# Kernel optimization log

Hardware: AMD Instinct MI355X
Metric: run time of the kernel (lower is better)

Reference implementation:

```python
import jax, jax.numpy as jnp
from jax import lax

D_MODEL = 1024
BATCH = 8
SEQ = 2048
DEPTH = 2
DEC_BATCH = 32
DEC_SEQ = 8
PAST_LEN = 8192

HEAD_DIM = 64
POOL_WIDTH = D_MODEL // 4
POOL_WINDOWS = (2, 4, 8, 16)
POOL_GROUP = POOL_WIDTH // len(POOL_WINDOWS)
POOL_HIST = max(POOL_WINDOWS) - 1
ATTN_WIDTH = 3 * D_MODEL // 8
DIL_PAIRS = ((128, 1), (512, 4), (2048, 16))
N_DIL = len(DIL_PAIRS)
ATTN_HEADS = ATTN_WIDTH // HEAD_DIM
HEADS_PER_DIL = ATTN_HEADS // N_DIL
ATTN_OUT = HEADS_PER_DIL * HEAD_DIM
CONV_WIDTH = D_MODEL - POOL_WIDTH - ATTN_WIDTH
CONV_K = 3
ROPE_DIM = HEAD_DIM // 4
ROPE_THETA = 500000.0
D_FF = 4 * D_MODEL
IN_COLS = POOL_WIDTH + 3 * ATTN_WIDTH + 3 * CONV_WIDTH
MIX_OUT = POOL_WIDTH + ATTN_OUT + CONV_WIDTH
EPS = 1e-6
NEG_INF = -1e30


def rmsnorm(x, g):
    xf = x.astype(jnp.float32)
    y = xf * lax.rsqrt(jnp.mean(xf * xf, axis=-1, keepdims=True) + EPS)
    return (y * g.astype(jnp.float32)).astype(x.dtype)


def partial_rope(x, pos):
    half = ROPE_DIM // 2
    inv = jnp.power(jnp.float32(ROPE_THETA), -jnp.arange(half, dtype=jnp.float32) / half)
    ang = pos.astype(jnp.float32)[:, None] * inv[None, :]
    cos = jnp.cos(ang)[:, None, :]
    sin = jnp.sin(ang)[:, None, :]
    xf = x.astype(jnp.float32)
    x1 = xf[..., :half]
    x2 = xf[..., half:ROPE_DIM]
    out = jnp.concatenate([x1 * cos - x2 * sin, x2 * cos + x1 * sin, xf[..., ROPE_DIM:]], axis=-1)
    return out.astype(x.dtype)


def softmax_stats(s):
    m = jnp.max(s, axis=-1, keepdims=True)
    p = jnp.exp(s - m)
    den = jnp.sum(p, axis=-1, keepdims=True)
    return p / den, (m + jnp.log(den))[..., 0]


def pool_mix(u_hist, u_new, pos, pool_w, pool_scale):
    n, t, c = u_new.shape
    u_ext = jnp.concatenate([u_hist, u_new], axis=1).astype(jnp.float32)
    cs = jnp.concatenate([jnp.zeros((n, 1, c), jnp.float32), jnp.cumsum(u_ext, axis=1)], axis=1)
    end = cs[:, POOL_HIST + 1:]
    uf = u_new.astype(jnp.float32)
    outs = []
    for j, w in enumerate(POOL_WINDOWS):
        sl = slice(j * POOL_GROUP, (j + 1) * POOL_GROUP)
        win_sum = end[..., sl] - cs[:, POOL_HIST + 1 - w:POOL_HIST + 1 - w + t, sl]
        cnt = jnp.minimum(pos + 1, w).astype(jnp.float32)[None, :, None]
        outs.append(win_sum / cnt - uf[..., sl])
    d = jnp.stack(outs, axis=2).astype(u_new.dtype)
    y = jnp.einsum("ntgc,gcd->ntgd", d, pool_w).reshape(n, t, POOL_WIDTH)
    return y * pool_scale


def conv_mix(z_hist, z_new, conv_w):
    t = z_new.shape[1]
    z_ext = jnp.concatenate([z_hist, z_new], axis=1)
    return sum(conv_w[i] * z_ext[:, i:i + t] for i in range(CONV_K))


def band_attn(q, k, v, n_back):
    n, l, h, dh = q.shape
    qb_len = n_back
    nb = -(-l // qb_len)
    lp = nb * qb_len
    pad = ((0, 0), (0, lp - l), (0, 0), (0, 0))

    def blocks(a):
        return jnp.pad(a, pad).reshape(n, nb, qb_len, h, dh)

    def with_prev(a):
        prev = jnp.concatenate([jnp.zeros_like(a[:, :1]), a[:, :-1]], axis=1)
        return jnp.concatenate([prev, a], axis=2)

    qb = blocks(q)
    kk = with_prev(blocks(k))
    vv = with_prev(blocks(v))
    s = jnp.einsum("nbqhd,nbkhd->nbhqk", qb, kk, preferred_element_type=jnp.float32) * (HEAD_DIM ** -0.5)
    qi = jnp.arange(qb_len)[:, None]
    ki = jnp.arange(2 * qb_len)[None, :]
    dist = qi + qb_len - ki
    blk = jnp.arange(nb)[:, None, None]
    valid = (dist >= 0) & (dist <= n_back) & (blk * qb_len - qb_len + ki >= 0)
    s = jnp.where(valid[None, :, None], s, NEG_INF)
    p, lse = softmax_stats(s)
    o = jnp.einsum("nbhqk,nbkhd->nbqhd", p, vv.astype(jnp.float32)).reshape(n, lp, h, dh)[:, :l]
    lse = lse.transpose(0, 1, 3, 2).reshape(n, lp, h)[:, :l]
    return o, lse


def dilated_prompt(q, k, v, window, dil):
    b, s, h, dh = q.shape
    m = s // dil

    def to_res(a):
        return a.reshape(b, m, dil, h, dh).transpose(0, 2, 1, 3, 4).reshape(b * dil, m, h, dh)

    o, lse = band_attn(to_res(q), to_res(k), to_res(v), window // dil)
    o = o.reshape(b, dil, m, h, dh).transpose(0, 2, 1, 3, 4).reshape(b, s, h, dh)
    lse = lse.reshape(b, dil, m, h).transpose(0, 2, 1, 3).reshape(b, s, h)
    return o, lse


def dilated_sample(q, k_ext, v_ext, start_pos, window, dil):
    t = q.shape[1]
    n_keys = window // dil + 1
    idx = window + jnp.arange(t)[:, None] - dil * jnp.arange(n_keys)[None, :]
    kg = k_ext[:, idx]
    vg = v_ext[:, idx]
    s = jnp.einsum("nthd,ntjhd->nthj", q, kg, preferred_element_type=jnp.float32) * (HEAD_DIM ** -0.5)
    valid = (start_pos - window + idx) >= 0
    s = jnp.where(valid[None, :, None, :], s, NEG_INF)
    p, lse = softmax_stats(s)
    o = jnp.einsum("nthj,ntjhd->nthd", p, vg.astype(jnp.float32))
    return o, lse


def trunk_layer(x, pos, is_prompt, pool_hist, conv_hist, kv_bufs,
                norm1_g, w_in, q_norm_g, k_norm_g, pool_w, pool_scale, conv_w,
                w_out, norm2_g, w_up, w_down):
    n, t, _ = x.shape
    h = rmsnorm(x, norm1_g)
    proj = jnp.einsum("ntd,dc->ntc", h, w_in)
    cuts = [POOL_WIDTH, POOL_WIDTH + ATTN_WIDTH, POOL_WIDTH + 2 * ATTN_WIDTH, POOL_WIDTH + 3 * ATTN_WIDTH,
            POOL_WIDTH + 3 * ATTN_WIDTH + CONV_WIDTH, POOL_WIDTH + 3 * ATTN_WIDTH + 2 * CONV_WIDTH]
    u, q, k, v, gb, gc, gh = jnp.split(proj, cuts, axis=-1)

    y_pool = pool_mix(pool_hist, u, pos, pool_w, pool_scale)
    new_pool = jnp.concatenate([pool_hist, u], axis=1)[:, -POOL_HIST:]

    q = partial_rope(rmsnorm(q.reshape(n, t, ATTN_HEADS, HEAD_DIM), q_norm_g), pos)
    k = partial_rope(rmsnorm(k.reshape(n, t, ATTN_HEADS, HEAD_DIM), k_norm_g), pos)
    v = v.reshape(n, t, ATTN_HEADS, HEAD_DIM)
    outs, lses, new_kv = [], [], []
    for g, (window, dil) in enumerate(DIL_PAIRS):
        hs = slice(g * HEADS_PER_DIL, (g + 1) * HEADS_PER_DIL)
        qg, kg, vg = q[:, :, hs], k[:, :, hs], v[:, :, hs]
        kv_ext = jnp.concatenate([kv_bufs[g], jnp.stack([kg, vg], axis=2)], axis=1)
        if is_prompt:
            o, lse = dilated_prompt(qg, kg, vg, window, dil)
        else:
            o, lse = dilated_sample(qg, kv_ext[:, :, 0], kv_ext[:, :, 1], pos[0], window, dil)
        outs.append(o)
        lses.append(lse)
        new_kv.append(kv_ext[:, -window:])
    wts = jax.nn.softmax(jnp.stack(lses, axis=0), axis=0)
    y_attn = jnp.sum(wts[..., None] * jnp.stack(outs, axis=0), axis=0)
    y_attn = y_attn.reshape(n, t, ATTN_OUT).astype(x.dtype)

    z = gc * gh
    y_conv = gb * conv_mix(conv_hist, z, conv_w)
    new_conv = jnp.concatenate([conv_hist, z], axis=1)[:, -(CONV_K - 1):]

    mixed = jnp.concatenate([y_pool, y_attn, y_conv], axis=-1)
    x = x + jnp.einsum("ntc,cd->ntd", mixed, w_out)

    hf = jnp.einsum("ntd,df->ntf", rmsnorm(x, norm2_g), w_up)
    x = x + jnp.einsum("ntf,fd->ntd", jnp.square(jax.nn.relu(hf)), w_down)
    return x, new_pool, new_conv, new_kv


def setup_inputs(seed: int = 0) -> dict:
    key = jax.random.key(seed)
    ks = jax.random.split(key, 24)
    f32 = jnp.float32

    def nrm(k, shape, scale):
        return jax.random.normal(k, shape, f32) * scale

    kv_shape = lambda w: (DEPTH, DEC_BATCH, w, 2, HEADS_PER_DIL, HEAD_DIM)
    return {
        "x_prompt": nrm(ks[0], (BATCH, SEQ, D_MODEL), 1.0),
        "x_sample": nrm(ks[1], (DEC_BATCH, DEC_SEQ, D_MODEL), 1.0),
        "state_pool": nrm(ks[2], (DEPTH, DEC_BATCH, POOL_HIST, POOL_WIDTH), 1.0),
        "state_conv": nrm(ks[3], (DEPTH, DEC_BATCH, CONV_K - 1, CONV_WIDTH), 1.0),
        "cache_kv_w128": nrm(ks[4], kv_shape(DIL_PAIRS[0][0]), 1.0),
        "cache_kv_w512": nrm(ks[5], kv_shape(DIL_PAIRS[1][0]), 1.0),
        "cache_kv_w2048": nrm(ks[6], kv_shape(DIL_PAIRS[2][0]), 1.0),
        "norm1_g": 1.0 + nrm(ks[7], (DEPTH, D_MODEL), 0.02),
        "w_in": nrm(ks[8], (DEPTH, D_MODEL, IN_COLS), D_MODEL ** -0.5),
        "q_norm_g": 1.0 + nrm(ks[9], (DEPTH, HEAD_DIM), 0.02),
        "k_norm_g": 1.0 + nrm(ks[10], (DEPTH, HEAD_DIM), 0.02),
        "pool_w": nrm(ks[11], (DEPTH, len(POOL_WINDOWS), POOL_GROUP, POOL_GROUP), POOL_GROUP ** -0.5),
        "pool_scale": 1.0 + nrm(ks[12], (DEPTH, POOL_WIDTH), 0.02),
        "conv_w": nrm(ks[13], (DEPTH, CONV_K, CONV_WIDTH), CONV_K ** -0.5),
        "w_out": nrm(ks[14], (DEPTH, MIX_OUT, D_MODEL), MIX_OUT ** -0.5),
        "norm2_g": 1.0 + nrm(ks[15], (DEPTH, D_MODEL), 0.02),
        "w_up": nrm(ks[16], (DEPTH, D_MODEL, D_FF), D_MODEL ** -0.5),
        "w_down": nrm(ks[17], (DEPTH, D_FF, D_MODEL), D_FF ** -0.5),
    }


def reference(x_prompt, x_sample, state_pool, state_conv, cache_kv_w128, cache_kv_w512, cache_kv_w2048,
              norm1_g, w_in, q_norm_g, k_norm_g, pool_w, pool_scale, conv_w, w_out, norm2_g, w_up, w_down):
    b, s, _ = x_prompt.shape
    pos_p = jnp.arange(s, dtype=jnp.int32)
    pos_s = PAST_LEN + jnp.arange(x_sample.shape[1], dtype=jnp.int32)
    caches = (cache_kv_w128, cache_kv_w512, cache_kv_w2048)
    xp, xs = x_prompt, x_sample
    pool_p, conv_p, kv_p = [], [], [[] for _ in DIL_PAIRS]
    pool_s, conv_s, kv_s = [], [], [[] for _ in DIL_PAIRS]
    for layer in range(DEPTH):
        wts = (norm1_g[layer], w_in[layer], q_norm_g[layer], k_norm_g[layer], pool_w[layer], pool_scale[layer],
               conv_w[layer], w_out[layer], norm2_g[layer], w_up[layer], w_down[layer])
        zero_kv = [jnp.zeros((b, w, 2, HEADS_PER_DIL, HEAD_DIM), xp.dtype) for (w, _) in DIL_PAIRS]
        xp, np_pool, np_conv, np_kv = trunk_layer(
            xp, pos_p, True,
            jnp.zeros((b, POOL_HIST, POOL_WIDTH), xp.dtype),
            jnp.zeros((b, CONV_K - 1, CONV_WIDTH), xp.dtype),
            zero_kv, *wts)
        xs, ns_pool, ns_conv, ns_kv = trunk_layer(
            xs, pos_s, False, state_pool[layer], state_conv[layer],
            [c[layer] for c in caches], *wts)
        pool_p.append(np_pool)
        conv_p.append(np_conv)
        pool_s.append(ns_pool)
        conv_s.append(ns_conv)
        for g in range(N_DIL):
            kv_p[g].append(np_kv[g])
            kv_s[g].append(ns_kv[g])
    return (xp, xs,
            jnp.stack(pool_p), jnp.stack(conv_p),
            jnp.stack(kv_p[0]), jnp.stack(kv_p[1]), jnp.stack(kv_p[2]),
            jnp.stack(pool_s), jnp.stack(conv_s),
            jnp.stack(kv_s[0]), jnp.stack(kv_s[1]), jnp.stack(kv_s[2]))
```

## Files before the change

kernel.hip:

```cpp
#include <hip/hip_runtime.h>
#include <hip/hip_cooperative_groups.h>
#include <cstdio>
namespace cg = cooperative_groups;

typedef unsigned short u16;
using bf16x8 = __attribute__((ext_vector_type(8))) short;
using f32x4 = __attribute__((ext_vector_type(4))) float;
using f32x16 = __attribute__((ext_vector_type(16))) float;

constexpr int NP = 16384, NS = 256, MT = NP + NS;
constexpr int D = 1024, IC = 2560, MC = 768, FF = 4096;
constexpr float EPS = 1e-6f;
constexpr int C_U = 0, C_Q = 256, C_K = 640, C_V = 1024, C_GB = 1408, C_GC = 1792, C_GH = 2176;
constexpr size_t O_YP = 0;
constexpr size_t O_YS = O_YP + (size_t)NP * D;
constexpr size_t O_POOLP = O_YS + (size_t)NS * D;
constexpr size_t O_CONVP = O_POOLP + 2 * 8 * 15 * 256;
constexpr size_t O_KV128P = O_CONVP + 2 * 8 * 2 * 384;
constexpr size_t O_KV512P = O_KV128P + (size_t)2 * 8 * 128 * 256;
constexpr size_t O_KV2048P = O_KV512P + (size_t)2 * 8 * 512 * 256;
constexpr size_t O_POOLS = O_KV2048P + (size_t)2 * 8 * 2048 * 256;
constexpr size_t O_CONVS = O_POOLS + 2 * 32 * 15 * 256;
constexpr size_t O_KV128S = O_CONVS + 2 * 32 * 2 * 384;
constexpr size_t O_KV512S = O_KV128S + (size_t)2 * 32 * 128 * 256;
constexpr size_t O_KV2048S = O_KV512S + (size_t)2 * 32 * 512 * 256;

struct Params {
  const float *x_prompt, *x_sample, *state_pool, *state_conv, *kv_in[3];
  const float *norm1_g, *w_in, *q_norm_g, *k_norm_g, *pool_w, *pool_scale, *conv_w, *w_out, *norm2_g, *w_up, *w_down;
  float* out;
  u16 *wt_in, *wt_out, *wt_up, *wt_down, *pwT;
  u16 *xg, *proj, *mixed, *hf;
  float *sumsq, *opart, *lse, *rope;
  unsigned* bar;
  u16* scr16; float* scrss; float* scrf;
};

extern __shared__ __attribute__((aligned(16))) unsigned char smem[];
typedef __attribute__((address_space(3))) void* LDSP;

__device__ __forceinline__ u16 f2bf(float f) { unsigned u = __float_as_uint(f); u += 0x7fffu + ((u >> 16) & 1u); return (u16)(u >> 16); }
__device__ __forceinline__ float bf2f(u16 h) { return __uint_as_float(((unsigned)h) << 16); }
__device__ __forceinline__ float bfs2f(short h) { return __uint_as_float(((unsigned)(u16)h) << 16); }
__device__ __forceinline__ unsigned pack2(float a, float b) { return (unsigned)f2bf(a) | ((unsigned)f2bf(b) << 16); }
__device__ __forceinline__ int opaque_tid(const int wave_s) {
  int l; asm volatile("v_mbcnt_lo_u32_b32 %0, -1, 0\n\tv_mbcnt_hi_u32_b32 %0, -1, %0" : "=v"(l));
  return wave_s * 64 + l;
}
__device__ __forceinline__ int opaque_lane() {
  int l; asm volatile("v_mbcnt_lo_u32_b32 %0, -1, 0\n\tv_mbcnt_hi_u32_b32 %0, -1, %0" : "=v"(l));
  return l;
}
#define XB_TMO      128
#define XB_XCNT(j)  (256  + 64 * (j))
#define XB_XSUB(j)  (1280 + 64 * (j))
#define XB_XGEN(j)  (2304 + 64 * (j))
#define XB_TOP      3328
#define XB_TOPGEN   3392
#define XCD_BAR_WORDS 3456
#define XB_SPIN_CAP (1u << 18)
constexpr int BAR_LDS_OFF = 131072;
__device__ __forceinline__ unsigned xb_ld(unsigned* p)              { return __hip_atomic_load(p, __ATOMIC_RELAXED, __HIP_MEMORY_SCOPE_AGENT); }
__device__ __forceinline__ unsigned xb_add(unsigned* p, unsigned v) { return __hip_atomic_fetch_add(p, v, __ATOMIC_RELAXED, __HIP_MEMORY_SCOPE_AGENT); }
__device__ __forceinline__ unsigned xb_xcc_id() { return (unsigned)__builtin_amdgcn_s_getreg((3 << 11) | 20) & 0xFu; }
#define XB_SPIN(cond, bar) do { unsigned _sp = 0; while (cond) { __builtin_amdgcn_s_sleep(1); \
    if ((++_sp & 255u) == 0u) { if (xb_ld(&(bar)[XB_TMO])) break; if (_sp > XB_SPIN_CAP) { atomicAdd(&(bar)[XB_TMO], 1u); break; } } } } while (0)
__device__ __forceinline__ void xcd_barrier_complete(unsigned* bar, unsigned x, unsigned& nloc, unsigned& nx) {
  const unsigned G = gridDim.x;
  unsigned sum, cnt, mine, sp = 0u;
  for (;;) {
    sum = 0u; cnt = 0u; mine = 0u;
#pragma unroll
    for (unsigned j = 0; j < 16; ++j) { const unsigned c = xb_ld(&bar[XB_XCNT(j)]); sum += c; cnt += (c > 0u) ? 1u : 0u; mine = (j == x) ? c : mine; }
    if (sum == G) break;
    __builtin_amdgcn_s_sleep(1);
    if ((++sp & 255u) == 0u) { if (xb_ld(&bar[XB_TMO])) break; if (sp > XB_SPIN_CAP) { atomicAdd(&bar[XB_TMO], 1u); break; } }
  }
  nloc = mine > 0u ? mine : 1u; nx = cnt > 0u ? cnt : 1u;
}
__device__ __forceinline__ void grid_bar(unsigned* bar, const int wave_s) {
  asm volatile("s_waitcnt vmcnt(0)" ::: "memory");
  __syncthreads();
  if (opaque_tid(wave_s) == 0) {
    volatile __attribute__((address_space(3))) unsigned* st = (volatile __attribute__((address_space(3))) unsigned*)(smem + BAR_LDS_OFF);
    const unsigned x = xb_xcc_id();
    __builtin_amdgcn_s_waitcnt(0);
    unsigned nloc = st[0], nx = st[1];
    if (nloc == 0u) { xcd_barrier_complete(bar, x, nloc, nx); st[0] = nloc; st[1] = nx; }
    const unsigned old = xb_add(&bar[XB_XSUB(x)], 1u);
    const unsigned gen = old / nloc;
    if (old + 1u == (gen + 1u) * nloc) {
      __builtin_amdgcn_fence(__ATOMIC_RELEASE, "agent");
      asm volatile("s_waitcnt vmcnt(0)" ::: "memory");
      const unsigned og = xb_add(&bar[XB_TOP], 1u);
      const unsigned tg = og / nx;
      if (og + 1u == (tg + 1u) * nx) xb_add(&bar[XB_TOPGEN], 1u);
      else XB_SPIN(xb_ld(&bar[XB_TOPGEN]) == tg, bar);
// ... 177 lines not shown
          if (MODE == 1 || MODE == 3) rsv[ai][m] = e.sumsq_in[(size_t)erow + ai * HALF + wr * 64 + m * 16 + fr];
        }
#pragma unroll
      for (int ai = 0; ai < 2; ++ai)
#pragma unroll
        for (int m = 0; m < 4; ++m) {
          const int lrow = ai * HALF + wr * 64 + m * 16 + fr;
          const size_t grow = (size_t)erow + lrow;
          float rs = 0.f, ssq = 0.f;
          if (MODE == 1 || MODE == 3) rs = rsqrtf(rsv[ai][m] * (1.0f / 1024.0f) + EPS);
#pragma unroll
          for (int bj = 0; bj < 2; ++bj)
            epi8<MODE>(e, acc[ai][bj][m][0], acc[ai][bj][m][1], rs, grow, ecol + bj * HALF + wc * 32 + fq * 8, ssq);
          if (MODE == 2 && e.sumsq_out) {
            ssq += __shfl_xor(ssq, 16); ssq += __shfl_xor(ssq, 32);
            if (fq == 0) atomicAdd(e.sumsq_out + grow, ssq);
          }
          SCHED;
        }
    }
    if (tt < nwg) ACC_INIT(brow, bcol);
    if (dry) WAIT_V(0); else WAIT_V(16);
  }
  WAIT_V(0);
#undef SA
#undef SB
#undef STAGE
#undef STAGEB
#undef STAGE_
#undef LDA
#undef LDB
#undef MMA
}

#define MFMA32(a, b, c) __builtin_amdgcn_mfma_f32_32x32x16_bf16((a), (b), (c), 0, 0, 0)

template <int MODE>
__device__ __forceinline__ void sample_gemm(const u16* __restrict__ A, const u16* __restrict__ Bt, const int N, const int K, const GemmEpi e, const int wave_s, const int b0, const int nb) {
  const int bi = (int)blockIdx.x - b0;
  if (bi < 0 || bi >= nb) return;
  const int tid = opaque_tid(wave_s);
  const int lane = tid & 63, wid = tid >> 6;
  const int i = lane & 31, h = lane >> 5;
  const int ntask = 8 * (N / 32);
  const int ks = K / 8;
  float* red = (float*)smem;
  for (int id = bi; id < ntask; id += nb) {
    const int r0 = (id & 7) * 32, c0 = (id >> 3) * 32;
    const u16* ap = A + (size_t)(NP + r0 + i) * K + wid * ks + 8 * h;
    const u16* bp = Bt + (size_t)(c0 + i) * K + wid * ks + 8 * h;
    f32x16 acc;
#pragma unroll
    for (int q = 0; q < 16; ++q) acc[q] = 0.f;
#pragma unroll 8
    for (int k = 0; k < ks; k += 16) {
      const bf16x8 a = *(const bf16x8*)(ap + k);
      const bf16x8 b = *(const bf16x8*)(bp + k);
      acc = MFMA32(b, a, acc);
    }
#pragma unroll
    for (int q = 0; q < 4; ++q)
      *(float4*)(red + (wid * 32 + i) * 36 + 8 * q + 4 * h) = make_float4(acc[4 * q], acc[4 * q + 1], acc[4 * q + 2], acc[4 * q + 3]);
    __syncthreads();
    if (tid < 256) {
      const int row = tid >> 3, c4 = (tid & 7) * 4;
      f32x4 s4; s4[0] = 0.f; s4[1] = 0.f; s4[2] = 0.f; s4[3] = 0.f;
#pragma unroll
      for (int w = 0; w < 8; ++w) {
        const float4 v = *(const float4*)(red + (w * 32 + row) * 36 + c4);
        s4[0] += v.x; s4[1] += v.y; s4[2] += v.z; s4[3] += v.w;
      }
      const int srow = r0 + row, col0 = c0 + c4;
      const size_t grow = (size_t)NP + srow;
      float rs = 0.f, ssq = 0.f;
      if (MODE == 1 || MODE == 3) rs = rsqrtf(e.sumsq_in[grow] * (1.0f / 1024.0f) + EPS);
      epi4<MODE, true>(e, s4, rs, grow, col0, ssq);
      if (MODE == 2 && e.sumsq_out) {
        ssq += __shfl_xor(ssq, 1); ssq += __shfl_xor(ssq, 2); ssq += __shfl_xor(ssq, 4);
        if ((tid & 7) == 0) atomicAdd(e.sumsq_out + grow, ssq);
      }
    }
    __syncthreads();
  }
}

template <int MODE>
__device__ __forceinline__ void sample_gemm64(const u16* __restrict__ A, const u16* __restrict__ Bt, const int N, const int K, const GemmEpi e, const int wave_s, const bool reverse) {
  const int tid = opaque_tid(wave_s);
  const int lane = tid & 63, wid = tid >> 6;
  const int i = lane & 31, h = lane >> 5;
  const int ri = wid & 1, ci = (wid >> 1) & 1, kh = wid >> 2;
  const int ntask = 4 * (N / 64);
  const int kspan = K / 2;
  float* red = (float*)smem;
  const int G = gridDim.x;
  for (int id = reverse ? G - 1 - (int)blockIdx.x : (int)blockIdx.x; id < ntask; id += G) {
    const int r0 = (id & 3) * 64 + ri * 32, c0 = (id >> 2) * 64 + ci * 32;
    const u16* ap = A + (size_t)(NP + r0 + i) * K + kh * kspan + 8 * h;
    const u16* bp = Bt + (size_t)(c0 + i) * K + kh * kspan + 8 * h;
    f32x16 acc;
#pragma unroll
    for (int q = 0; q < 16; ++q) acc[q] = 0.f;
#pragma unroll 16
    for (int k = 0; k < kspan; k += 16) {
      const bf16x8 a = *(const bf16x8*)(ap + k);
      const bf16x8 b = *(const bf16x8*)(bp + k);
      acc = MFMA32(b, a, acc);
// ... 22 lines not shown
__device__ __forceinline__ void kv_shift_copy(const Params& p, const int l, const int b0, const int nb, const int tid) {
  const int bi = (int)blockIdx.x - b0;
  if (bi < 0 || bi >= nb) return;
  const size_t gt = (size_t)bi * 512 + tid, ntd = (size_t)nb * 512;
#pragma unroll
  for (int g = 0; g < 3; ++g) {
    const int W = 128 << (2 * g);
    const size_t n4 = (size_t)32 * W * 64;
    const size_t oo = (g == 0) ? O_KV128S : (g == 1) ? O_KV512S : O_KV2048S;
    const f32x4* src = (const f32x4*)p.kv_in[g] + (size_t)l * n4;
    f32x4* dst = (f32x4*)(p.out + oo) + (size_t)l * n4;
    const unsigned per = (unsigned)W * 64u, lim = (unsigned)(W - 8) * 64u;
    for (size_t i0 = gt; i0 < n4; i0 += ntd * 8) {
      f32x4 v[8];
#pragma unroll
      for (int k = 0; k < 8; ++k) {
        const size_t i = i0 + (size_t)k * ntd;
        v[k] = (f32x4){0.f, 0.f, 0.f, 0.f};
        if (i < n4 && ((unsigned)i % per) < lim) v[k] = __builtin_nontemporal_load(src + i + 512);
      }
#pragma unroll
      for (int k = 0; k < 8; ++k) {
        const size_t i = i0 + (size_t)k * ntd;
        if (i < n4 && ((unsigned)i % per) < lim) __builtin_nontemporal_store(v[k], dst + i);
      }
    }
  }
}

__device__ __forceinline__ void tr_tile(const float* __restrict__ src, u16* __restrict__ dst, int K, int N, int k0, int n0, const int tid, const float* __restrict__ gain) {
  float* lt = (float*)smem;
  { const int kk = tid >> 4, n4 = tid & 15;
#pragma unroll
    for (int i = 0; i < 2; ++i) {
      const int k = kk + i * 32;
      const float4 v = *(const float4*)(src + (size_t)(k0 + k) * N + n0 + n4 * 4);
      float* d = lt + k * 65 + n4 * 4;
      d[0] = v.x; d[1] = v.y; d[2] = v.z; d[3] = v.w;
    } }
  __syncthreads();
  { const int n = tid >> 3, k8 = tid & 7;
    float f[8];
#pragma unroll
    for (int i = 0; i < 8; ++i) f[i] = lt[(k8 * 8 + i) * 65 + n] * (gain ? gain[k0 + k8 * 8 + i] : 1.0f);
    uint4 o; o.x = pack2(f[0], f[1]); o.y = pack2(f[2], f[3]); o.z = pack2(f[4], f[5]); o.w = pack2(f[6], f[7]);
    *(uint4*)(dst + (size_t)(n0 + n) * K + k0 + k8 * 8) = o; }
  __syncthreads();
}

__device__ __forceinline__ void phase0(const Params& p, const int wave_s) {
  const int tid = opaque_tid(wave_s), lane = tid & 63, wid = tid >> 6;
  const int gw = blockIdx.x * 8 + wid, nw = gridDim.x * 8;
  const size_t gt = (size_t)blockIdx.x * 512 + tid, ntd = (size_t)gridDim.x * 512;
  for (int row = gw; row < MT; row += nw) {
    const float4* xr = (const float4*)(row < NP ? p.x_prompt + (size_t)row * D : p.x_sample + (size_t)(row - NP) * D);
    float ss = 0.f;
#pragma unroll
    for (int i = 0; i < 4; ++i) {
      const float4 v = xr[lane + 64 * i];
      ss += v.x * v.x + v.y * v.y + v.z * v.z + v.w * v.w;
      uint2 o; o.x = pack2(v.x, v.y); o.y = pack2(v.z, v.w);
      *(uint2*)(p.xg + (size_t)row * D + (lane + 64 * i) * 4) = o;
    }
    ss = wave_sum(ss);
    if (lane == 0) p.sumsq[row] = ss;
  }
  for (size_t i = gt; i < (size_t)3 * MT; i += ntd) p.sumsq[MT + i] = 0.f;
  for (size_t i = gt; i < (size_t)2056 * 8; i += ntd) {
    const int pi = (int)(i >> 3), fi = (int)(i & 7);
    const int pos = pi < 2048 ? pi : 8192 + (pi - 2048);
    float inv;
    switch (fi) { case 0: inv = 1.0f; break; case 1: inv = 0.1939227432012558f; break; case 2: inv = 0.03760603070259094f; break;
      case 3: inv = 0.007292664609849453f; break; case 4: inv = 0.0014142135623842478f; break; case 5: inv = 0.00027424818836152554f; break;
      case 6: inv = 5.318296098266728e-05f; break; default: inv = 1.0313386155758053e-05f; break; }
    const float ang = (float)pos * inv;
    p.rope[pi * 16 + fi] = cosf(ang);
    p.rope[pi * 16 + 8 + fi] = sinf(ang);
  }
  {
    float* lt = (float*)smem;
    constexpr int QL = (640 + 192 + 1024 + 1024) / 4;
    for (int t = blockIdx.x; t < 2 * QL; t += gridDim.x) {
      const int l = t / QL; int r = t % QL;
      const float* src; u16* dst; int K, N; const float* gain = nullptr;
      if (r < 160) { src = p.w_in + (size_t)l * D * IC; dst = p.wt_in + (size_t)l * IC * D; K = D; N = IC; gain = p.norm1_g + l * D; }
      else if (r < 208) { r -= 160; src = p.w_out + (size_t)l * MC * D; dst = p.wt_out + (size_t)l * D * MC; K = MC; N = D; }
      else if (r < 464) { r -= 208; src = p.w_up + (size_t)l * D * FF; dst = p.wt_up + (size_t)l * FF * D; K = D; N = FF; gain = p.norm2_g + l * D; }
      else { r -= 464; src = p.w_down + (size_t)l * FF * D; dst = p.wt_down + (size_t)l * D * FF; K = FF; N = D; }
      const int nq = N / 256;
      const int k0 = (r / nq) * 64, n0 = (r % nq) * 256;
      { const int kk = tid >> 6, n4 = tid & 63;
        float4 v[8];
#pragma unroll
        for (int i = 0; i < 8; ++i) v[i] = *(const float4*)(src + (size_t)(k0 + kk + 8 * i) * N + n0 + n4 * 4);
#pragma unroll
        for (int i = 0; i < 8; ++i) {
          const float gg = gain ? gain[k0 + kk + 8 * i] : 1.0f;
          *(float4*)(lt + (kk + 8 * i) * 260 + n4 * 4) = make_float4(v[i].x * gg, v[i].y * gg, v[i].z * gg, v[i].w * gg);
        } }
      __syncthreads();
      { const int n = tid >> 1, kh = (tid & 1) * 32;
        u16* dp = dst + (size_t)(n0 + n) * K + k0 + kh;
#pragma unroll
        for (int c = 0; c < 4; ++c) {
          float f[8];
#pragma unroll
          for (int i = 0; i < 8; ++i) f[i] = lt[(kh + c * 8 + i) * 260 + n];
          uint4 o; o.x = pack2(f[0], f[1]); o.y = pack2(f[2], f[3]); o.z = pack2(f[4], f[5]); o.w = pack2(f[6], f[7]);
          *(uint4*)(dp + c * 8) = o;
        } }
      __syncthreads();
    }
    for (int t = blockIdx.x; t < 8; t += gridDim.x)
      tr_tile(p.pool_w + (size_t)t * 4096, p.pwT + (size_t)t * 4096, 64, 64, 0, 0, tid, nullptr);
  }
}


__device__ __forceinline__ void load_qk(const u16* __restrict__ rowp, const float* __restrict__ ropep, const float* __restrict__ gain,
                                        const float scale, bf16x8 out[4], const int h) {
  float f[4][8];
  float ss = 0.f;
#pragma unroll
  for (int s = 0; s < 4; ++s) {
    const bf16x8 raw = *(const bf16x8*)(rowp + 16 * s + 8 * h);
#pragma unroll
    for (int j = 0; j < 8; ++j) { f[s][j] = bfs2f(raw[j]); ss += f[s][j] * f[s][j]; }
  }
  ss += __shfl_xor(ss, 32);
  const float inv = rsqrtf(ss * (1.0f / 64.0f) + EPS);
#pragma unroll
  for (int s = 0; s < 4; ++s) {
    const float4 g0 = *(const float4*)(gain + 16 * s + 8 * h), g1 = *(const float4*)(gain + 16 * s + 8 * h + 4);
    f[s][0] *= inv * g0.x; f[s][1] *= inv * g0.y; f[s][2] *= inv * g0.z; f[s][3] *= inv * g0.w;
    f[s][4] *= inv * g1.x; f[s][5] *= inv * g1.y; f[s][6] *= inv * g1.z; f[s][7] *= inv * g1.w;
  }
  {
    const float4 c0 = *(const float4*)(ropep), c1 = *(const float4*)(ropep + 4), s0 = *(const float4*)(ropep + 8), s1 = *(const float4*)(ropep + 12);
    const float cs[8] = {c0.x, c0.y, c0.z, c0.w, c1.x, c1.y, c1.z, c1.w};
    const float sn[8] = {s0.x, s0.y, s0.z, s0.w, s1.x, s1.y, s1.z, s1.w};
#pragma unroll
    for (int j = 0; j < 8; ++j) {
      const float other = __shfl_xor(f[0][j], 32);
      f[0][j] = (h == 0) ? (f[0][j] * cs[j] - other * sn[j]) : (f[0][j] * cs[j] + other * sn[j]);
    }
  }
#pragma unroll
  for (int s = 0; s < 4; ++s)
#pragma unroll
    for (int j = 0; j < 8; ++j) out[s][j] = (short)f2bf(f[s][j] * scale);
}

template <bool SAMPLE>
__device__ __forceinline__ void attn_task(const Params& p, const int layer, const int task, const int wid) {
  const int lane = opaque_lane();
  int g, hslot, b, r, tile, nq;
  if (!SAMPLE) {
    const int c = task & 63; int tmp = task >> 6; g = tmp % 3; tmp /= 3; hslot = tmp & 1; b = tmp >> 1;
    const int tpc = 64 >> (2 * g);
    r = c / tpc; tile = c % tpc; nq = 32;
  } else {
    b = task / 26; const int rem = task % 26; hslot = rem / 13; const int c = rem % 13;
    if (c == 0) { g = 0; r = 0; nq = 8; } else if (c < 5) { g = 1; r = c - 1; nq = 2; } else { g = 2; r = c - 5; nq = 1; }
    tile = 4;
  }
  const int dl = 1 << (2 * g);
  const int W = 128 << (2 * g);
  const int m0 = tile * 32;
  const int head = 2 * g + hslot;
  const u16* projb = SAMPLE ? p.proj + (size_t)(NP + b * 8) * IC : p.proj + (size_t)b * 2048 * IC;
  const int ropeb = SAMPLE ? 2048 : 0;
  const float* cache = SAMPLE ? ((g == 0) ? p.kv_in[0] : (g == 1) ? p.kv_in[1] : p.kv_in[2]) + (size_t)(layer * 32 + b) * W * 256 + hslot * 64 : nullptr;
  const int qi = lane & 31, h = lane >> 5;
  int tq;
  if (SAMPLE) tq = r + dl * (qi < nq ? qi : 0); else tq = (m0 + qi) * dl + r;
  bf16x8 qf[4];
  load_qk(projb + (size_t)tq * IC + C_Q + head * 64, p.rope + (ropeb + tq) * 16, p.q_norm_g + layer * 64, 0.125f, qf, h);
  const int kt_lo = SAMPLE ? 0 : max(0, 4 - tile);
  f32x16 sacc[5];
#pragma unroll
  for (int kt = 0; kt < 5; ++kt) {
#pragma unroll
    for (int i = 0; i < 16; ++i) sacc[kt][i] = 0.f;
    if (kt >= kt_lo) {
      bf16x8 kf[4];
      if (SAMPLE && kt < 4) {
        const float* kp = cache + (size_t)(r + dl * (32 * kt + qi)) * 256 + 8 * h;
#pragma unroll
        for (int s = 0; s < 4; ++s) {
          const float4 x0 = *(const float4*)(kp + 16 * s), x1 = *(const float4*)(kp + 16 * s + 4);
          kf[s][0] = (short)f2bf(x0.x); kf[s][1] = (short)f2bf(x0.y); kf[s][2] = (short)f2bf(x0.z); kf[s][3] = (short)f2bf(x0.w);
          kf[s][4] = (short)f2bf(x1.x); kf[s][5] = (short)f2bf(x1.y); kf[s][6] = (short)f2bf(x1.z); kf[s][7] = (short)f2bf(x1.w);
        }
      } else {
        int tk;
        if (SAMPLE) tk = r + dl * (qi < nq ? qi : 0); else tk = (m0 - 128 + 32 * kt + qi) * dl + r;
        load_qk(projb + (size_t)tk * IC + C_K + head * 64, p.rope + (ropeb + tk) * 16, p.k_norm_g + layer * 64, 1.0f, kf, h);
      }
#pragma unroll
      for (int s = 0; s < 4; ++s) sacc[kt] = MFMA32(kf[s], qf[s], sacc[kt]);
    }
  }
  float mx = -1e30f;
#pragma unroll
  for (int kt = 0; kt < 5; ++kt)
#pragma unroll
    for (int rr = 0; rr < 16; ++rr) {
      const int keyrow = (rr & 3) + 8 * (rr >> 2) + 4 * h;
      const int dist = 128 - 32 * kt + qi - keyrow;
      const bool valid = (kt >= kt_lo) && dist >= 0 && dist <= 128;
      const float s = valid ? sacc[kt][rr] : -1e30f;
      sacc[kt][rr] = s;
      mx = fmaxf(mx, s);
    }
  mx = fmaxf(mx, __shfl_xor(mx, 32));
  float sum = 0.f;
#pragma unroll
  for (int kt = 0; kt < 5; ++kt)
#pragma unroll
    for (int rr = 0; rr < 16; ++rr) {
      const float s = sacc[kt][rr];
      const float ex = (s > -1e29f) ? __expf(s - mx) : 0.f;
      sacc[kt][rr] = ex;
      sum += ex;
    }
  sum += __shfl_xor(sum, 32);
  bf16x8 pfa[5][2];
#pragma unroll
  for (int kt = 0; kt < 5; ++kt)
#pragma unroll
    for (int s2 = 0; s2 < 2; ++s2)
#pragma unroll
      for (int j = 0; j < 8; ++j) pfa[kt][s2][j] = (short)f2bf(sacc[kt][8 * s2 + j]);
  f32x16 oacc[2];
#pragma unroll
  for (int i = 0; i < 16; ++i) { oacc[0][i] = 0.f; oacc[1][i] = 0.f; }
  u16* vt = (u16*)(smem + wid * 16384);
  const int srow = lane >> 1, shf = (lane & 1) * 32;
#pragma unroll
  for (int kt = 0; kt < 5; ++kt) {
    if (kt >= kt_lo) {
      u16* vb = vt + (kt & 1) * (32 * 72);
      if (SAMPLE && kt < 4) {
        const float* vp = cache + (size_t)(r + dl * (32 * kt + srow)) * 256 + 128 + shf;
#pragma unroll
        for (int c = 0; c < 4; ++c) {
          const float4 x0 = *(const float4*)(vp + 8 * c), x1 = *(const float4*)(vp + 8 * c + 4);
          uint4 o; o.x = pack2(x0.x, x0.y); o.y = pack2(x0.z, x0.w); o.z = pack2(x1.x, x1.y); o.w = pack2(x1.z, x1.w);
          *(uint4*)(vb + srow * 72 + shf + 8 * c) = o;
        }
      } else {
        int tk;
        if (SAMPLE) tk = r + dl * (srow < nq ? srow : 0); else tk = (m0 - 128 + 32 * kt + srow) * dl + r;
        const u16* vp = projb + (size_t)tk * IC + C_V + head * 64 + shf;
#pragma unroll
        for (int c = 0; c < 4; ++c) *(uint4*)(vb + srow * 72 + shf + 8 * c) = *(const uint4*)(vp + 8 * c);
      }
#pragma unroll
      for (int s2 = 0; s2 < 2; ++s2) {
        bf16x8 v0, v1;
#pragma unroll
        for (int j = 0; j < 8; ++j) {
          const int kr = 16 * s2 + 8 * (j >> 2) + 4 * h + (j & 3);
          v0[j] = (short)vb[kr * 72 + qi]; v1[j] = (short)vb[kr * 72 + qi + 32];
        }
        oacc[0] = MFMA32(v0, pfa[kt][s2], oacc[0]);
        oacc[1] = MFMA32(v1, pfa[kt][s2], oacc[1]);
      }
    }
  }
  const float isum = 1.0f / sum;
  const size_t rowq = SAMPLE ? (size_t)NP + b * 8 + tq : (size_t)b * 2048 + tq;
  if (!SAMPLE || qi < nq) {
    float* op = p.opart + ((size_t)g * MT + rowq) * 128 + hslot * 64;
#pragma unroll
    for (int db = 0; db < 2; ++db)
#pragma unroll
      for (int i4 = 0; i4 < 4; ++i4) {
        float4 o; o.x = oacc[db][4 * i4] * isum; o.y = oacc[db][4 * i4 + 1] * isum; o.z = oacc[db][4 * i4 + 2] * isum; o.w = oacc[db][4 * i4 + 3] * isum;
        *(float4*)(op + db * 32 + 8 * i4 + 4 * h) = o;
      }
    if (h == 0) p.lse[((size_t)g * MT + rowq) * 2 + hslot] = mx + __logf(sum);
  }
}

__device__ __forceinline__ void kv_row_task(const Params& p, const int l, const int row, const int lane) {
  const int hl = lane < 48 ? lane : 47;
  const int head = hl >> 3, c8 = hl & 7;
  int b, t, ridx;
  const bool prompt = row < NP;
  if (prompt) { b = row >> 11; t = row & 2047; ridx = t; } else { b = (row - NP) >> 3; t = (row - NP) & 7; ridx = 2048 + t; }
  const u16* pr = p.proj + (size_t)row * IC;
  const bf16x8 kr = *(const bf16x8*)(pr + C_K + hl * 8);
  const bf16x8 vr = *(const bf16x8*)(pr + C_V + hl * 8);
  float f[8]; float ss = 0.f;
#pragma unroll
  for (int j = 0; j < 8; ++j) { f[j] = bfs2f(kr[j]); ss += f[j] * f[j]; }
  ss += __shfl_xor(ss, 1); ss += __shfl_xor(ss, 2); ss += __shfl_xor(ss, 4);
  const float inv = rsqrtf(ss * (1.0f / 64.0f) + EPS);
  const float* gk = p.k_norm_g + l * 64 + c8 * 8;
#pragma unroll
  for (int j = 0; j < 8; ++j) f[j] *= inv * gk[j];
  const float* rp = p.rope + ridx * 16;
#pragma unroll
  for (int j = 0; j < 8; ++j) {
    const float other = __shfl_xor(f[j], 1);
    const float cs = rp[j], sn = rp[8 + j];
    if (c8 == 0) f[j] = f[j] * cs - other * sn;
    else if (c8 == 1) f[j] = f[j] * cs + other * sn;
  }
  const int g = head >> 1, hh = head & 1;
  const int W = 128 << (2 * g);
  float* dst = nullptr;
  if (prompt) {
    const int r = t - (2048 - W);
    const size_t base = (g == 0) ? O_KV128P : (g == 1) ? O_KV512P : O_KV2048P;
    if (r >= 0) dst = p.out + base + ((size_t)(l * 8 + b) * W + r) * 256 + hh * 64 + c8 * 8;
  } else {
    const int r = W - 8 + t;
    const size_t base = (g == 0) ? O_KV128S : (g == 1) ? O_KV512S : O_KV2048S;
    dst = p.out + base + ((size_t)(l * 32 + b) * W + r) * 256 + hh * 64 + c8 * 8;
  }
  if (dst && lane < 48) {
    *(float4*)(dst) = make_float4(f[0], f[1], f[2], f[3]);
    *(float4*)(dst + 4) = make_float4(f[4], f[5], f[6], f[7]);
    *(float4*)(dst + 128) = make_float4(bfs2f(vr[0]), bfs2f(vr[1]), bfs2f(vr[2]), bfs2f(vr[3]));
    *(float4*)(dst + 132) = make_float4(bfs2f(vr[4]), bfs2f(vr[5]), bfs2f(vr[6]), bfs2f(vr[7]));
  }
}

__device__ __forceinline__ void phaseA(const Params& p, const int l, const int wave_s) {
  const int tid = opaque_tid(wave_s);
  const int lane = tid & 63, wid = tid >> 6;
  const int gw = blockIdx.x * 8 + wid, nw = gridDim.x * 8;
  for (int task = gw; task < 832 + 3072; task += nw) { if (task < 832) attn_task<true>(p, l, task, wid); else attn_task<false>(p, l, task - 832, wid); }
  for (int row = nw - 1 - gw; row < MT; row += nw) kv_row_task(p, l, row, lane);
}

template <int GRP>
__device__ __forceinline__ void pool_task(const Params& p, const int l, const int task, const int lane) {
  const int tile = task >> 2; constexpr int grp = GRP;
  const int qi = lane & 31, h = lane >> 5;
  const int row = tile * 32 + qi;
  constexpr int w = 2 << GRP;
  const bool prompt = row < NP;
  int n, t; float cnt;
  if (prompt) { n = row >> 11; t = row & 2047; cnt = (float)min(t + 1, w); } else { n = (row - NP) >> 3; t = (row - NP) & 7; cnt = (float)w; }
  const float icnt = 1.0f / cnt;
  f32x16 acc[2];
#pragma unroll
  for (int i = 0; i < 16; ++i) { acc[0][i] = 0.f; acc[1][i] = 0.f; }
  const u16* pw = p.pwT + (size_t)(l * 4 + grp) * 4096;
#pragma unroll
  for (int s = 0; s < 4; ++s) {
    const int c0 = grp * 64 + 16 * s + 8 * h;
    float sum[8], own[8];
#pragma unroll
    for (int j = 0; j < 8; ++j) { sum[j] = 0.f; own[j] = 0.f; }
#pragma unroll
    for (int i = 0; i < w; ++i) {
      const int tt = t - i;
      float v[8];
      if (tt >= 0) {
        const bf16x8 raw = *(const bf16x8*)(p.proj + (size_t)(row - i) * IC + C_U + c0);
#pragma unroll
        for (int j = 0; j < 8; ++j) v[j] = bfs2f(raw[j]);
      } else if (!prompt) {
        const float* sp = p.state_pool + ((size_t)(l * 32 + n) * 15 + 15 + tt) * 256 + c0;
        const float4 a = *(const float4*)sp, bb = *(const float4*)(sp + 4);
        v[0] = a.x; v[1] = a.y; v[2] = a.z; v[3] = a.w; v[4] = bb.x; v[5] = bb.y; v[6] = bb.z; v[7] = bb.w;
      } else {
#pragma unroll
        for (int j = 0; j < 8; ++j) v[j] = 0.f;
      }
#pragma unroll
      for (int j = 0; j < 8; ++j) sum[j] += v[j];
      if (i == 0) {
#pragma unroll
        for (int j = 0; j < 8; ++j) own[j] = v[j];
      }
    }
    bf16x8 df;
#pragma unroll
    for (int j = 0; j < 8; ++j) df[j] = (short)f2bf(sum[j] * icnt - own[j]);
    const bf16x8 a0 = *(const bf16x8*)(pw + (size_t)qi * 64 + 16 * s + 8 * h);
    const bf16x8 a1 = *(const bf16x8*)(pw + (size_t)(qi + 32) * 64 + 16 * s + 8 * h);
    acc[0] = MFMA32(a0, df, acc[0]);
    acc[1] = MFMA32(a1, df, acc[1]);
  }
  const float* ps = p.pool_scale + l * 256 + grp * 64;
  u16* mp = p.mixed + (size_t)row * MC + grp * 64;
#pragma unroll
  for (int db = 0; db < 2; ++db)
#pragma unroll
    for (int i4 = 0; i4 < 4; ++i4) {
      const int dd0 = db * 32 + 8 * i4 + 4 * h;
      const float4 sc = *(const float4*)(ps + dd0);
      uint2 o; o.x = pack2(acc[db][4 * i4] * sc.x, acc[db][4 * i4 + 1] * sc.y); o.y = pack2(acc[db][4 * i4 + 2] * sc.z, acc[db][4 * i4 + 3] * sc.w);
      *(uint2*)(mp + dd0) = o;
    }
}

__device__ __forceinline__ void phaseB(const Params& p, const int l, const int wave_s) {
  const int tid = opaque_tid(wave_s), lane = tid & 63, wid = tid >> 6;
  const int gw = blockIdx.x * 8 + wid, nw = gridDim.x * 8;
  const size_t gt = (size_t)blockIdx.x * 512 + tid, ntd = (size_t)gridDim.x * 512;
  for (int task = gw; task < 520 * 4; task += nw) {
    switch (task & 3) { case 0: pool_task<0>(p, l, task, lane); break; case 1: pool_task<1>(p, l, task, lane); break;
                        case 2: pool_task<2>(p, l, task, lane); break; default: pool_task<3>(p, l, task, lane); break; }
  }
  for (size_t idx = gt; idx < (size_t)MT * 48; idx += ntd) {
    const int row = (int)(idx / 48), ch = (int)(idx % 48) * 8;
    const bool prompt = row < NP;
    int n, t;
    if (prompt) { n = row >> 11; t = row & 2047; } else { n = (row - NP) >> 3; t = (row - NP) & 7; }
    float z[3][8];
#pragma unroll
    for (int i = 0; i < 3; ++i) {
      const int tt = t - 2 + i;
      if (tt >= 0) {
        const u16* pr = p.proj + (size_t)(row - 2 + i) * IC;
        const bf16x8 gc = *(const bf16x8*)(pr + C_GC + ch), gh = *(const bf16x8*)(pr + C_GH + ch);
#pragma unroll
        for (int j = 0; j < 8; ++j) z[i][j] = bfs2f(gc[j]) * bfs2f(gh[j]);
      } else if (!prompt) {
        const float* sp = p.state_conv + ((size_t)(l * 32 + n) * 2 + 2 + tt) * 384 + ch;
        const float4 a = *(const float4*)sp, bb = *(const float4*)(sp + 4);
        z[i][0] = a.x; z[i][1] = a.y; z[i][2] = a.z; z[i][3] = a.w; z[i][4] = bb.x; z[i][5] = bb.y; z[i][6] = bb.z; z[i][7] = bb.w;
      } else {
#pragma unroll
        for (int j = 0; j < 8; ++j) z[i][j] = 0.f;
      }
    }
    const bf16x8 gb = *(const bf16x8*)(p.proj + (size_t)row * IC + C_GB + ch);
    const float* cw = p.conv_w + (size_t)l * 3 * 384 + ch;
    float y[8];
#pragma unroll
    for (int j = 0; j < 8; ++j) y[j] = bfs2f(gb[j]) * (cw[j] * z[0][j] + cw[384 + j] * z[1][j] + cw[768 + j] * z[2][j]);
    uint4 o; o.x = pack2(y[0], y[1]); o.y = pack2(y[2], y[3]); o.z = pack2(y[4], y[5]); o.w = pack2(y[6], y[7]);
    *(uint4*)(p.mixed + (size_t)row * MC + 384 + ch) = o;
    float* so = nullptr;
    if (prompt) { if (t >= 2046) so = p.out + O_CONVP + ((size_t)(l * 8 + n) * 2 + (t - 2046)) * 384 + ch; }
    else { if (t >= 6) so = p.out + O_CONVS + ((size_t)(l * 32 + n) * 2 + (t - 6)) * 384 + ch; }
    if (so) { *(float4*)so = make_float4(z[2][0], z[2][1], z[2][2], z[2][3]); *(float4*)(so + 4) = make_float4(z[2][4], z[2][5], z[2][6], z[2][7]); }
  }
  for (size_t idx = gt; idx < (size_t)MT * 16; idx += ntd) {
    const int row = (int)(idx >> 4), chunk = (int)(idx & 15);
    const int hslot = chunk >> 3, d0 = (chunk & 7) * 8;
    float lg[3];
#pragma unroll
    for (int g = 0; g < 3; ++g) lg[g] = p.lse[((size_t)g * MT + row) * 2 + hslot];
    const float m = fmaxf(lg[0], fmaxf(lg[1], lg[2]));
    float wg[3]; wg[0] = __expf(lg[0] - m); wg[1] = __expf(lg[1] - m); wg[2] = __expf(lg[2] - m);
    const float iw = 1.0f / (wg[0] + wg[1] + wg[2]);
    float y[8];
#pragma unroll
    for (int j = 0; j < 8; ++j) y[j] = 0.f;
#pragma unroll
    for (int g = 0; g < 3; ++g) {
      const float* op = p.opart + ((size_t)g * MT + row) * 128 + hslot * 64 + d0;
      const float4 a = *(const float4*)op, bb = *(const float4*)(op + 4);
      const float ww = wg[g] * iw;
      y[0] += ww * a.x; y[1] += ww * a.y; y[2] += ww * a.z; y[3] += ww * a.w; y[4] += ww * bb.x; y[5] += ww * bb.y; y[6] += ww * bb.z; y[7] += ww * bb.w;
    }
    uint4 o; o.x = pack2(y[0], y[1]); o.y = pack2(y[2], y[3]); o.z = pack2(y[4], y[5]); o.w = pack2(y[6], y[7]);
    *(uint4*)(p.mixed + (size_t)row * MC + 256 + hslot * 64 + d0) = o;
  }
  for (size_t idx = gt; idx < (size_t)8 * 15 * 256; idx += ntd) {
    const int c = (int)(idx & 255); const int bi = (int)(idx >> 8); const int i = bi % 15, b = bi / 15;
    p.out[O_POOLP + (size_t)l * 8 * 15 * 256 + idx] = bf2f(p.proj[((size_t)b * 2048 + 2033 + i) * IC + C_U + c]);
  }
  for (size_t idx = gt; idx < (size_t)32 * 15 * 256; idx += ntd) {
    const int c = (int)(idx & 255); const int bi = (int)(idx >> 8); const int i = bi % 15, n = bi / 15;
    float v;
    if (i < 7) v = p.state_pool[((size_t)(l * 32 + n) * 15 + 8 + i) * 256 + c];
    else v = bf2f(p.proj[((size_t)NP + n * 8 + (i - 7)) * IC + C_U + c]);
    p.out[O_POOLS + (size_t)l * 32 * 15 * 256 + idx] = v;
  }
}

#ifndef PROBEV
#define PROBEV 0
#endif
#ifndef REPM
#define REPM 0
#endif
#define NREP(k) (1 + ((REPM >> (k)) & 1))
typedef const __attribute__((address_space(4))) Params* CP;
#if defined(__HIP_DEVICE_COMPILE__)
#define LOAD_PARAMS() CP pp_ = (CP)__builtin_amdgcn_kernarg_segment_ptr(); asm volatile("" : "+s"(pp_)); const Params p = *pp_
#else
#define LOAD_PARAMS() const Params& p = p_unused
#endif
__global__ void __launch_bounds__(512, 2) mega(const Params p_unused, const int ph_lo, const int ph_hi) {
  const int wave_s = __builtin_amdgcn_readfirstlane((int)(threadIdx.x >> 6));
  if (ph_hi == -12345) cg::this_grid().sync();
  {
// ... 101 lines not shown
```

Baseline: 1.294 ms.

## Use hardware bf16 packing, batch row loads, and reuse conv inputs across rows

```diff
diff --git a/kernel.hip b/kernel.hip
--- a/kernel.hip
+++ b/kernel.hip
@@ -39,10 +39,15 @@
 extern __shared__ __attribute__((aligned(16))) unsigned char smem[];
 typedef __attribute__((address_space(3))) void* LDSP;
 
-__device__ __forceinline__ u16 f2bf(float f) { unsigned u = __float_as_uint(f); u += 0x7fffu + ((u >> 16) & 1u); return (u16)(u >> 16); }
+typedef __bf16 bf16x2_t __attribute__((ext_vector_type(2)));
+typedef float f32x2_t __attribute__((ext_vector_type(2)));
+__device__ __forceinline__ unsigned pack2(float a, float b) { f32x2_t v = {a, b}; bf16x2_t r = __builtin_convertvector(v, bf16x2_t); return __builtin_bit_cast(unsigned, r); }
+__device__ __forceinline__ u16 f2bf(float f) { return (u16)(pack2(f, 0.f) & 0xffffu); }
+typedef unsigned u32x4_t __attribute__((ext_vector_type(4)));
+__device__ __forceinline__ bf16x8 pack8(float a, float b, float c, float d, float e, float f, float g, float h) {
+  u32x4_t t = {pack2(a, b), pack2(c, d), pack2(e, f), pack2(g, h)}; return __builtin_bit_cast(bf16x8, t); }
 __device__ __forceinline__ float bf2f(u16 h) { return __uint_as_float(((unsigned)h) << 16); }
 __device__ __forceinline__ float bfs2f(short h) { return __uint_as_float(((unsigned)(u16)h) << 16); }
-__device__ __forceinline__ unsigned pack2(float a, float b) { return (unsigned)f2bf(a) | ((unsigned)f2bf(b) << 16); }
 __device__ __forceinline__ int opaque_tid(const int wave_s) {
   int l; asm volatile("v_mbcnt_lo_u32_b32 %0, -1, 0\n\tv_mbcnt_hi_u32_b32 %0, -1, %0" : "=v"(l));
   return wave_s * 64 + l;
@@ -326,7 +331,7 @@
     f32x16 acc;
 #pragma unroll
     for (int q = 0; q < 16; ++q) acc[q] = 0.f;
-#pragma unroll 8
+#pragma unroll 16
     for (int k = 0; k < ks; k += 16) {
       const bf16x8 a = *(const bf16x8*)(ap + k);
       const bf16x8 b = *(const bf16x8*)(bp + k);
@@ -455,18 +460,31 @@
   const int tid = opaque_tid(wave_s), lane = tid & 63, wid = tid >> 6;
   const int gw = blockIdx.x * 8 + wid, nw = gridDim.x * 8;
   const size_t gt = (size_t)blockIdx.x * 512 + tid, ntd = (size_t)gridDim.x * 512;
-  for (int row = gw; row < MT; row += nw) {
-    const float4* xr = (const float4*)(row < NP ? p.x_prompt + (size_t)row * D : p.x_sample + (size_t)(row - NP) * D);
-    float ss = 0.f;
-#pragma unroll
-    for (int i = 0; i < 4; ++i) {
-      const float4 v = xr[lane + 64 * i];
-      ss += v.x * v.x + v.y * v.y + v.z * v.z + v.w * v.w;
-      uint2 o; o.x = pack2(v.x, v.y); o.y = pack2(v.z, v.w);
-      *(uint2*)(p.xg + (size_t)row * D + (lane + 64 * i) * 4) = o;
-    }
-    ss = wave_sum(ss);
-    if (lane == 0) p.sumsq[row] = ss;
+  for (int row0 = gw; row0 < MT; row0 += 2 * nw) {
+    float4 v[2][4];
+#pragma unroll
+    for (int u = 0; u < 2; ++u) {
+      const int row = min(row0 + u * nw, MT - 1);
+      const float4* xr = (const float4*)(row < NP ? p.x_prompt + (size_t)row * D : p.x_sample + (size_t)(row - NP) * D);
+#pragma unroll
+      for (int i = 0; i < 4; ++i) v[u][i] = xr[lane + 64 * i];
+    }
+#pragma unroll
+    for (int u = 0; u < 2; ++u) {
+      const int row = row0 + u * nw;
+      if (row < MT) {
+        float ss = 0.f;
+#pragma unroll
+        for (int i = 0; i < 4; ++i) {
+          const float4 x = v[u][i];
+          ss += x.x * x.x + x.y * x.y + x.z * x.z + x.w * x.w;
+          uint2 o; o.x = pack2(x.x, x.y); o.y = pack2(x.z, x.w);
+          *(uint2*)(p.xg + (size_t)row * D + (lane + 64 * i) * 4) = o;
+        }
+        ss = wave_sum(ss);
+        if (lane == 0) p.sumsq[row] = ss;
+      }
+    }
   }
   for (size_t i = gt; i < (size_t)3 * MT; i += ntd) p.sumsq[MT + i] = 0.f;
   for (size_t i = gt; i < (size_t)2056 * 8; i += ntd) {
@@ -550,8 +568,7 @@
   }
 #pragma unroll
   for (int s = 0; s < 4; ++s)
-#pragma unroll
-    for (int j = 0; j < 8; ++j) out[s][j] = (short)f2bf(f[s][j] * scale);
+    out[s] = pack8(f[s][0] * scale, f[s][1] * scale, f[s][2] * scale, f[s][3] * scale, f[s][4] * scale, f[s][5] * scale, f[s][6] * scale, f[s][7] * scale);
 }
 
 template <bool SAMPLE>
@@ -592,8 +609,7 @@
 #pragma unroll
         for (int s = 0; s < 4; ++s) {
           const float4 x0 = *(const float4*)(kp + 16 * s), x1 = *(const float4*)(kp + 16 * s + 4);
-          kf[s][0] = (short)f2bf(x0.x); kf[s][1] = (short)f2bf(x0.y); kf[s][2] = (short)f2bf(x0.z); kf[s][3] = (short)f2bf(x0.w);
-          kf[s][4] = (short)f2bf(x1.x); kf[s][5] = (short)f2bf(x1.y); kf[s][6] = (short)f2bf(x1.z); kf[s][7] = (short)f2bf(x1.w);
+          kf[s] = pack8(x0.x, x0.y, x0.z, x0.w, x1.x, x1.y, x1.z, x1.w);
         }
       } else {
         int tk;
@@ -633,8 +649,7 @@
   for (int kt = 0; kt < 5; ++kt)
 #pragma unroll
     for (int s2 = 0; s2 < 2; ++s2)
-#pragma unroll
-      for (int j = 0; j < 8; ++j) pfa[kt][s2][j] = (short)f2bf(sacc[kt][8 * s2 + j]);
+      pfa[kt][s2] = pack8(sacc[kt][8 * s2], sacc[kt][8 * s2 + 1], sacc[kt][8 * s2 + 2], sacc[kt][8 * s2 + 3], sacc[kt][8 * s2 + 4], sacc[kt][8 * s2 + 5], sacc[kt][8 * s2 + 6], sacc[kt][8 * s2 + 7]);
   f32x16 oacc[2];
 #pragma unroll
   for (int i = 0; i < 16; ++i) { oacc[0][i] = 0.f; oacc[1][i] = 0.f; }
@@ -687,15 +702,12 @@
   }
 }
 
-__device__ __forceinline__ void kv_row_task(const Params& p, const int l, const int row, const int lane) {
+__device__ __forceinline__ void kv_row_task(const Params& p, const int l, const int row, const int lane, const bf16x8 kr, const bf16x8 vr) {
   const int hl = lane < 48 ? lane : 47;
   const int head = hl >> 3, c8 = hl & 7;
   int b, t, ridx;
   const bool prompt = row < NP;
   if (prompt) { b = row >> 11; t = row & 2047; ridx = t; } else { b = (row - NP) >> 3; t = (row - NP) & 7; ridx = 2048 + t; }
-  const u16* pr = p.proj + (size_t)row * IC;
-  const bf16x8 kr = *(const bf16x8*)(pr + C_K + hl * 8);
-  const bf16x8 vr = *(const bf16x8*)(pr + C_V + hl * 8);
   float f[8]; float ss = 0.f;
 #pragma unroll
   for (int j = 0; j < 8; ++j) { f[j] = bfs2f(kr[j]); ss += f[j] * f[j]; }
@@ -737,7 +749,19 @@
   const int lane = tid & 63, wid = tid >> 6;
   const int gw = blockIdx.x * 8 + wid, nw = gridDim.x * 8;
   for (int task = gw; task < 832 + 3072; task += nw) { if (task < 832) attn_task<true>(p, l, task, wid); else attn_task<false>(p, l, task - 832, wid); }
-  for (int row = nw - 1 - gw; row < MT; row += nw) kv_row_task(p, l, row, lane);
+  for (int row0 = nw - 1 - gw; row0 < MT; row0 += 4 * nw) {
+    const int hl = lane < 48 ? lane : 47;
+    bf16x8 kr[4], vr[4];
+#pragma unroll
+    for (int u = 0; u < 4; ++u) {
+      const int rc = min(row0 + u * nw, MT - 1);
+      const u16* pr = p.proj + (size_t)rc * IC;
+      kr[u] = *(const bf16x8*)(pr + C_K + hl * 8);
+      vr[u] = *(const bf16x8*)(pr + C_V + hl * 8);
+    }
+#pragma unroll
+    for (int u = 0; u < 4; ++u) if (row0 + u * nw < MT) kv_row_task(p, l, row0 + u * nw, lane, kr[u], vr[u]);
+  }
 }
 
 template <int GRP>
@@ -783,9 +807,8 @@
         for (int j = 0; j < 8; ++j) own[j] = v[j];
       }
     }
-    bf16x8 df;
-#pragma unroll
-    for (int j = 0; j < 8; ++j) df[j] = (short)f2bf(sum[j] * icnt - own[j]);
+    const bf16x8 df = pack8(sum[0] * icnt - own[0], sum[1] * icnt - own[1], sum[2] * icnt - own[2], sum[3] * icnt - own[3],
+                            sum[4] * icnt - own[4], sum[5] * icnt - own[5], sum[6] * icnt - own[6], sum[7] * icnt - own[7]);
     const bf16x8 a0 = *(const bf16x8*)(pw + (size_t)qi * 64 + 16 * s + 8 * h);
     const bf16x8 a1 = *(const bf16x8*)(pw + (size_t)(qi + 32) * 64 + 16 * s + 8 * h);
     acc[0] = MFMA32(a0, df, acc[0]);
@@ -812,17 +835,17 @@
     switch (task & 3) { case 0: pool_task<0>(p, l, task, lane); break; case 1: pool_task<1>(p, l, task, lane); break;
                         case 2: pool_task<2>(p, l, task, lane); break; default: pool_task<3>(p, l, task, lane); break; }
   }
-  for (size_t idx = gt; idx < (size_t)MT * 48; idx += ntd) {
-    const int row = (int)(idx / 48), ch = (int)(idx % 48) * 8;
-    const bool prompt = row < NP;
-    int n, t;
-    if (prompt) { n = row >> 11; t = row & 2047; } else { n = (row - NP) >> 3; t = (row - NP) & 7; }
-    float z[3][8];
-#pragma unroll
-    for (int i = 0; i < 3; ++i) {
-      const int tt = t - 2 + i;
+  for (size_t idx = gt; idx < (size_t)(MT / 4) * 48; idx += ntd) {
+    const int row0 = (int)(idx / 48) * 4, ch = (int)(idx % 48) * 8;
+    const bool prompt = row0 < NP;
+    int n, t0;
+    if (prompt) { n = row0 >> 11; t0 = row0 & 2047; } else { n = (row0 - NP) >> 3; t0 = (row0 - NP) & 7; }
+    float z[6][8];
+#pragma unroll
+    for (int i = 0; i < 6; ++i) {
+      const int tt = t0 - 2 + i;
       if (tt >= 0) {
-        const u16* pr = p.proj + (size_t)(row - 2 + i) * IC;
+        const u16* pr = p.proj + (size_t)(row0 - 2 + i) * IC;
         const bf16x8 gc = *(const bf16x8*)(pr + C_GC + ch), gh = *(const bf16x8*)(pr + C_GH + ch);
 #pragma unroll
         for (int j = 0; j < 8; ++j) z[i][j] = bfs2f(gc[j]) * bfs2f(gh[j]);
@@ -835,17 +858,24 @@
         for (int j = 0; j < 8; ++j) z[i][j] = 0.f;
       }
     }
-    const bf16x8 gb = *(const bf16x8*)(p.proj + (size_t)row * IC + C_GB + ch);
     const float* cw = p.conv_w + (size_t)l * 3 * 384 + ch;
-    float y[8];
-#pragma unroll
-    for (int j = 0; j < 8; ++j) y[j] = bfs2f(gb[j]) * (cw[j] * z[0][j] + cw[384 + j] * z[1][j] + cw[768 + j] * z[2][j]);
-    uint4 o; o.x = pack2(y[0], y[1]); o.y = pack2(y[2], y[3]); o.z = pack2(y[4], y[5]); o.w = pack2(y[6], y[7]);
-    *(uint4*)(p.mixed + (size_t)row * MC + 384 + ch) = o;
-    float* so = nullptr;
-    if (prompt) { if (t >= 2046) so = p.out + O_CONVP + ((size_t)(l * 8 + n) * 2 + (t - 2046)) * 384 + ch; }
-    else { if (t >= 6) so = p.out + O_CONVS + ((size_t)(l * 32 + n) * 2 + (t - 6)) * 384 + ch; }
-    if (so) { *(float4*)so = make_float4(z[2][0], z[2][1], z[2][2], z[2][3]); *(float4*)(so + 4) = make_float4(z[2][4], z[2][5], z[2][6], z[2][7]); }
+    float c0[8], c1[8], c2[8];
+#pragma unroll
+    for (int j = 0; j < 8; ++j) { c0[j] = cw[j]; c1[j] = cw[384 + j]; c2[j] = cw[768 + j]; }
+#pragma unroll
+    for (int u = 0; u < 4; ++u) {
+      const int row = row0 + u, t = t0 + u;
+      const bf16x8 gb = *(const bf16x8*)(p.proj + (size_t)row * IC + C_GB + ch);
+      float y[8];
+#pragma unroll
+      for (int j = 0; j < 8; ++j) y[j] = bfs2f(gb[j]) * (c0[j] * z[u][j] + c1[j] * z[u + 1][j] + c2[j] * z[u + 2][j]);
+      uint4 o; o.x = pack2(y[0], y[1]); o.y = pack2(y[2], y[3]); o.z = pack2(y[4], y[5]); o.w = pack2(y[6], y[7]);
+      *(uint4*)(p.mixed + (size_t)row * MC + 384 + ch) = o;
+      float* so = nullptr;
+      if (prompt) { if (t >= 2046) so = p.out + O_CONVP + ((size_t)(l * 8 + n) * 2 + (t - 2046)) * 384 + ch; }
+      else { if (t >= 6) so = p.out + O_CONVS + ((size_t)(l * 32 + n) * 2 + (t - 6)) * 384 + ch; }
+      if (so) { *(float4*)so = make_float4(z[u + 2][0], z[u + 2][1], z[u + 2][2], z[u + 2][3]); *(float4*)(so + 4) = make_float4(z[u + 2][4], z[u + 2][5], z[u + 2][6], z[u + 2][7]); }
+    }
   }
   for (size_t idx = gt; idx < (size_t)MT * 16; idx += ntd) {
     const int row = (int)(idx >> 4), chunk = (int)(idx & 15);
```

New measurement: 1.257 ms. 2.8% less time.
